# Kernel optimization log

Hardware: AMD Instinct MI355X
Metric: run time of the kernel (lower is better)

The kernel has to match this reference:

```python
import math
import jax, jax.numpy as jnp
from jax import lax
import numpy as np

D_MODEL = 1024
BATCH = 32
SEQ = 256
DEPTH = 2
DEC_BATCH = 4
DEC_SEQ = 4096

GRID_W = 64
CHUNK = 64
SUB = 16
EPS = 1e-6
D_FF = 2816
N_DIR = 2
N_BRANCH = 3
M_HEADS = 4
M_DK = 64
M_DV = 128
G_HEADS = 4
G_DK = 64
G_DV = 128
G_RANK = 16
G_TEMP = 16.0
H_HEADS = 4
H_DE = 64
H_DV = 128
MIX_W = 512

IN_SIZES = (
    M_HEADS * M_DK, M_HEADS * M_DK, M_HEADS * M_DV, M_HEADS * M_DV, N_DIR * 2 * M_HEADS,
    G_HEADS * G_DK, G_HEADS * G_DK, G_HEADS * G_DV, G_HEADS * G_DV, N_DIR * G_RANK,
    H_HEADS * H_DE, N_DIR * H_HEADS * H_DE, H_HEADS * H_DV, H_HEADS * H_DV,
    N_BRANCH * D_MODEL,
)
IN_COLS = sum(IN_SIZES)


def rmsnorm(x, w):
    x32 = x.astype(jnp.float32)
    y = x32 * lax.rsqrt(jnp.mean(x32 * x32, axis=-1, keepdims=True) + EPS)
    return y.astype(x.dtype) * w


def head_rmsnorm(x, w, n_heads):
    b, t, wd = x.shape
    xh = x.reshape(b, t, n_heads, wd // n_heads).astype(jnp.float32)
    xh = xh * lax.rsqrt(jnp.mean(xh * xh, axis=-1, keepdims=True) + EPS)
    return xh.reshape(b, t, wd) * w.astype(jnp.float32)


def to_heads(x, n_heads):
    b, t, _ = x.shape
    return x.reshape(b, t, n_heads, -1).transpose(0, 2, 1, 3)


def from_heads(x):
    b, h, t, d = x.shape
    return x.transpose(0, 2, 1, 3).reshape(b, t, h * d)


def dir_stack(fwd, bwd):
    return jnp.concatenate([fwd, jnp.flip(bwd, axis=2)], axis=1)


def dir_merge(o, n_heads):
    return o[:, :n_heads] + jnp.flip(o[:, n_heads:], axis=2)


def to_chunks(x):
    b, h, t = x.shape[:3]
    x = x.reshape(b, h, t // CHUNK, CHUNK, *x.shape[3:])
    return jnp.moveaxis(x, 2, 0)


def from_chunks(y):
    y = jnp.moveaxis(y, 0, 2)
    b, h, n, l = y.shape[:4]
    return y.reshape(b, h, n * l, *y.shape[4:])


def gated_linear_scan(q, k, v, log_a, s0):
    nb = CHUNK // SUB
    tri = jnp.tril(jnp.ones((SUB, SUB), bool))
    blk_lower = jnp.tril(jnp.ones((nb, nb), bool), -1)

    def step(s, inp):
        qc, kc, vc, la = inp
        b, h, l, dk = qc.shape
        dv = vc.shape[-1]
        g = jnp.cumsum(la, axis=2)
        o_inter = jnp.einsum('bhld,bhde->bhle', qc * jnp.exp(g), s)
        qs = qc.reshape(b, h, nb, SUB, dk)
        ks = kc.reshape(b, h, nb, SUB, dk)
        gs = g.reshape(b, h, nb, SUB, dk)
        vs = vc.reshape(b, h, nb, SUB, dv)
        g_end = gs[:, :, :, -1]
        q_off = qs[:, :, :, None] * jnp.exp(jnp.minimum(gs[:, :, :, None] - g_end[:, :, None, :, None], 0.0))
        k_off = ks * jnp.exp(g_end[:, :, :, None] - gs)
        a_off = jnp.einsum('bhijtd,bhjsd->bhijts', q_off, k_off) * blk_lower[:, :, None, None]
        o_off = jnp.einsum('bhijts,bhjse->bhite', a_off, vs)
        decay = jnp.exp(jnp.minimum(gs[:, :, :, :, None] - gs[:, :, :, None, :], 0.0))
        a_diag = jnp.einsum('bhntd,bhntsd,bhnsd->bhnts', qs, decay, ks) * tri
        o_diag = jnp.einsum('bhnts,bhnse->bhnte', a_diag, vs)
        o = o_inter + (o_off + o_diag).reshape(b, h, l, dv)
        g_last = g[:, :, -1]
        s_new = jnp.exp(g_last)[..., None] * s + jnp.einsum(
            'bhld,bhle->bhde', kc * jnp.exp(g_last[:, :, None] - g), vc)
        return s_new, o

    s_fin, o = lax.scan(step, s0, (to_chunks(q), to_chunks(k), to_chunks(v), to_chunks(log_a)))
    return from_chunks(o), s_fin


def mlstm_scan(q, k, v, log_i, log_f, c0, n0, m0):
    tri = jnp.tril(jnp.ones((CHUNK, CHUNK), bool))

    def step(carry, inp):
        c, n, m = carry
        qc, kc, vc, lic, lfc = inp
        b = jnp.cumsum(lfc, axis=-1)
        d = jnp.where(tri, b[..., :, None] - b[..., None, :] + lic[..., None, :], -jnp.inf)
        inter = b + m[..., None]
        m_t = jnp.maximum(inter, jnp.max(d, axis=-1))
        w = jnp.exp(d - m_t[..., None])
        sc = jnp.einsum('bhtd,bhsd->bhts', qc, kc) * w
        e_inter = jnp.exp(inter - m_t)
        num = jnp.einsum('bhts,bhse->bhte', sc, vc) + e_inter[..., None] * jnp.einsum('bhtd,bhde->bhte', qc, c)
        den = jnp.sum(sc, axis=-1) + e_inter * jnp.einsum('bhtd,bhd->bht', qc, n)
        h = num / jnp.maximum(jnp.abs(den), jnp.exp(-m_t))[..., None]
        b_last = b[..., -1]
        lw = b_last[..., None] - b + lic
        m_new = jnp.maximum(b_last + m, jnp.max(lw, axis=-1))
        ws = jnp.exp(lw - m_new[..., None])
        dec = jnp.exp(b_last + m - m_new)
        c_new = dec[..., None, None] * c + jnp.einsum('bhs,bhsd,bhse->bhde', ws, kc, vc)
        n_new = dec[..., None] * n + jnp.einsum('bhs,bhsd->bhd', ws, kc)
        return (c_new, n_new, m_new), h

    (c1, n1, m1), h = lax.scan(step, (c0, n0, m0), (to_chunks(q), to_chunks(k), to_chunks(v),
                                                  to_chunks(log_i), to_chunks(log_f)))
    return from_chunks(h), (c1, n1, m1)


def swiglu(h, w_in, w_out):
    gate, up = jnp.split(jnp.einsum('btd,df->btf', h, w_in), 2, axis=-1)
    return jnp.einsum('btf,fd->btd', jax.nn.silu(gate) * up, w_out)


def grid_position(n_tokens):
    rows = n_tokens // GRID_W
    quarter = D_MODEL // 4
    freqs = jnp.exp(-math.log(10000.0) * jnp.arange(quarter, dtype=jnp.float32) / quarter)
    r = jnp.arange(rows, dtype=jnp.float32)[:, None] * freqs
    cl = jnp.arange(GRID_W, dtype=jnp.float32)[:, None] * freqs
    r_emb = jnp.concatenate([jnp.sin(r), jnp.cos(r)], axis=-1)
    c_emb = jnp.concatenate([jnp.sin(cl), jnp.cos(cl)], axis=-1)
    emb = jnp.concatenate([jnp.broadcast_to(r_emb[:, None], (rows, GRID_W, D_MODEL // 2)),
                           jnp.broadcast_to(c_emb[None], (rows, GRID_W, D_MODEL // 2))], axis=-1)
    return emb.reshape(rows * GRID_W, D_MODEL)


def mixer(h, st, w_in, gate_bias_m, gla_w_up, gla_b, lb, head_norm, w_branch, w_out):
    f32 = jnp.float32
    b, t, _ = h.shape
    proj = jnp.einsum('btd,dc->btc', h, w_in).astype(f32)
    split_at = [int(s) for s in np.cumsum(IN_SIZES)[:-1]]
    (mq, mk, mv, mo, mif, gq, gk, gv, gr, glr, hq, hf, hv, hg, mg) = jnp.split(proj, split_at, axis=-1)
    c0, n0, m0, sg0, sh0 = [s.astype(f32) for s in st]

    q = to_heads(mq, M_HEADS) * (M_DK ** -0.5)
    k = to_heads(mk, M_HEADS)
    v = to_heads(mv, M_HEADS)
    gates = mif.reshape(b, t, N_DIR, 2, M_HEADS) + gate_bias_m.astype(f32)
    log_i = gates[:, :, :, 0].transpose(0, 2, 3, 1)
    log_f = jax.nn.log_sigmoid(gates[:, :, :, 1]).transpose(0, 2, 3, 1)
    h_m, (c1, n1, m1) = mlstm_scan(dir_stack(q, q), dir_stack(k, k), dir_stack(v, v),
                                   dir_stack(log_i[:, 0], log_i[:, 1]), dir_stack(log_f[:, 0], log_f[:, 1]),
                                   c0, n0, m0)
    y_m = jax.nn.sigmoid(mo) * head_rmsnorm(from_heads(dir_merge(h_m, M_HEADS)), head_norm[0], M_HEADS)

    q = to_heads(gq, G_HEADS) * (G_DK ** -0.5)
    k = to_heads(gk, G_HEADS)
    v = to_heads(gv, G_HEADS)
    la = jax.nn.log_sigmoid(jnp.einsum('btzr,zrc->btzc', glr.reshape(b, t, N_DIR, G_RANK), gla_w_up.astype(f32))
                            + gla_b.astype(f32)) / G_TEMP
    o_g, sg1 = gated_linear_scan(dir_stack(q, q), dir_stack(k, k), dir_stack(v, v),
                                 dir_stack(to_heads(la[:, :, 0], G_HEADS), to_heads(la[:, :, 1], G_HEADS)), sg0)
    y_g = jax.nn.silu(gr) * head_rmsnorm(from_heads(dir_merge(o_g, G_HEADS)), head_norm[1], G_HEADS)

    z = hf.reshape(b, t, N_DIR, H_HEADS * H_DE)
    lb = lb.astype(f32)
    log_fh = jnp.log(lb + (1.0 - lb) * jax.nn.sigmoid(z))
    key_h = (1.0 - lb) * jax.nn.sigmoid(-z)
    q = to_heads(hq, H_HEADS)
    i_v = to_heads(jax.nn.silu(hv), H_HEADS)
    o_h, sh1 = gated_linear_scan(dir_stack(q, q),
                                 dir_stack(to_heads(key_h[:, :, 0], H_HEADS), to_heads(key_h[:, :, 1], H_HEADS)),
                                 dir_stack(i_v, i_v),
                                 dir_stack(to_heads(log_fh[:, :, 0], H_HEADS), to_heads(log_fh[:, :, 1], H_HEADS)),
                                 sh0)
    y_h = jax.nn.silu(hg) * head_rmsnorm(from_heads(dir_merge(o_h, H_HEADS)), head_norm[2], H_HEADS)

    ys = jnp.stack([y_m, y_g, y_h], axis=2).astype(h.dtype)
    branch = jnp.einsum('btnc,ncd->btnd', ys, w_branch)
    merge_gate = jax.nn.sigmoid(mg).reshape(b, t, N_BRANCH, D_MODEL).astype(h.dtype)
    out = jnp.einsum('btd,de->bte', jnp.sum(merge_gate * branch, axis=2), w_out)
    return out.astype(h.dtype), (c1, n1, m1, sg1, sh1)


def trunk_layer(x, mod, pos, st, norm_pre, norm_post, w_ffn_in, w_ffn_out, w_in, gate_bias_m,
                gla_w_up, gla_b, lb, head_norm, w_branch, w_out):
    md = [mod[:, :, i] for i in range(9)]

    def modulate(x_, i, j):
        return rmsnorm(x_, norm_pre[j]) * (1.0 + md[i + 1]) + md[i]

    h = modulate(x, 0, 0)
    x = x + 0.5 * md[2] * rmsnorm(swiglu(h, w_ffn_in[0], w_ffn_out[0]), norm_post[0])
    h = modulate(x, 3, 1)
    if pos is not None:
        h = h + pos
    y, st = mixer(h, st, w_in, gate_bias_m, gla_w_up, gla_b, lb, head_norm, w_branch, w_out)
    x = x + md[5] * rmsnorm(y, norm_post[1])
    h = modulate(x, 6, 2)
    x = x + 0.5 * md[8] * rmsnorm(swiglu(h, w_ffn_in[1], w_ffn_out[1]), norm_post[2])
    return x, st


def setup_inputs(seed: int = 0) -> dict:
    key = jax.random.key(seed)
    ks = jax.random.split(key, 23)

    def nrm(k, shape, s):
        return jax.random.normal(k, shape, jnp.float32) * s

    gb = nrm(ks[16], (DEPTH, N_DIR, 2, M_HEADS), 1.0)
    mlstm_gate_bias = gb * jnp.array([0.1, 0.5], jnp.float32)[:, None] + jnp.array([0.0, 3.0], jnp.float32)[:, None]
    return {
        "x_prompt": nrm(ks[0], (BATCH, SEQ, D_MODEL), 1.0),
        "x_sample": nrm(ks[1], (DEC_BATCH, DEC_SEQ, D_MODEL), 1.0),
        "c": nrm(ks[2], (DEC_BATCH, D_MODEL), 1.0),
# ... rest of the reference not shown
```

## Files before the change

### kernel.hip

```cpp
#include <hip/hip_runtime.h>
#include <hip/hip_cooperative_groups.h>
#include <cstdio>
#include <cstdint>
namespace cg = cooperative_groups;

namespace pg8 {
#define PG8_LAS __attribute__((address_space(3)))
typedef unsigned short bf16_t;
typedef short bf16x8 __attribute__((ext_vector_type(8)));
typedef float f32x4 __attribute__((ext_vector_type(4)));
typedef unsigned u32x4 __attribute__((ext_vector_type(4)));
typedef unsigned u32x2 __attribute__((ext_vector_type(2)));
constexpr int BM = 256, BK = 64, HALF = 128, HTB = HALF * BK * 2, STAGE_BYTES = 8 * HTB, NXCD = 8, WGM = 8;

__host__ __device__ __forceinline__ int lds_byte(int r, int c) { const int st = (r >> 4) * 2 + (c >> 5), rr = r & 15, cc = c & 31, ob = rr * 64 + cc * 2; return st * 1024 + (ob ^ (((ob >> 9) & 1) << 5)); }
__host__ __device__ __forceinline__ void stage_rc(int b, int& R, int& C) { const int st = b / 1024, sb = b % 1024, swz = sb ^ (((sb >> 9) & 1) << 5); R = (st >> 1) * 16 + swz / 64; C = (st & 1) * 32 + (swz % 64) / 2; }
__host__ __device__ __forceinline__ int perm32(int rho) { const int n = rho >> 4, i = rho & 15; return 8 * (i >> 2) + 4 * n + (i & 3); }

struct Unit { int pm, pn; };
template <int M_, int N_, int K_, int LDA_, int LDB_> struct GemmT { const bf16_t* A; const bf16_t* Bt; static constexpr int M = M_, N = N_, K = K_, lda = LDA_, ldb = LDB_; };

template <int M_, int N_, int ADIV, int AMUL> struct StaticOrderT {
    static constexpr int nM = M_ / BM, nN = N_ / BM, nwg = nM * nN;
    int G, c;
    __device__ void init(int G_, int c_) { G = G_; c = c_; }
    __device__ __forceinline__ bool next(int i, Unit& u) const {
        const int L = i * G + c; if (L >= nwg) return false;
        int wgid = L; { constexpr int q = nwg / NXCD, r = nwg % NXCD; const int xcd = wgid % NXCD, off = wgid / NXCD; wgid = (xcd < r ? xcd * (q + 1) : r * (q + 1) + (xcd - r) * q) + off; }
        constexpr int nig = WGM * nN; const int gid = wgid / nig, fm = gid * WGM, gsz = (nM - fm) < WGM ? (nM - fm) : WGM;
        u.pm = fm + ((wgid % nig) % gsz); u.pn = (wgid % nig) / gsz; return true;
    }
    __device__ __forceinline__ int a_off(const Unit& u) const { return ADIV > 0 ? (u.pn / (ADIV > 0 ? ADIV : 1)) * AMUL : 0; }
    __device__ __forceinline__ void a_ready(const Unit&) const {}
    __device__ __forceinline__ void done(const Unit&) const {}
};

template <class GT, class Epi, class Sched, bool ALIGN_EPI = false, bool SP2 = false>
__device__ __forceinline__ void gemm_phase(PG8_LAS unsigned char* lds, const GT g, const Sched& S, const Epi& E) {
    int tid_ = threadIdx.x; asm volatile("" : "+v"(tid_));
    const int tid = tid_, wid = __builtin_amdgcn_readfirstlane(tid >> 6), lane = tid & 63, wr = wid >> 2, wc = wid & 3, fr = lane & 15, fq = lane >> 4;
    constexpr int K = GT::K, nt = K / BK;
    unsigned voffA[2], voffB[2];
#pragma unroll
    for (int i = 0; i < 2; ++i) { int R, C; stage_rc(tid * 16 + i * 8192, R, C); const int Rb = Epi::PERM ? ((R & ~31) + perm32(R & 31)) : R;
        voffA[i] = (unsigned)(R * GT::lda + C) * 2u; voffB[i] = (unsigned)(Rb * GT::ldb + C) * 2u; }
    constexpr size_t kstep = (size_t)(BK * 2);
    constexpr size_t hstepA = (size_t)HALF * GT::lda * 2, hstepB = (size_t)HALF * GT::ldb * 2;
    constexpr size_t tstepA = 2 * hstepA, tstepB = 2 * hstepB;
    const unsigned ldsw = (unsigned)wid * 1024u;
    const int aoff = lds_byte(wr * 64 + fr, fq * 8), boff = lds_byte(wc * 32 + fr, fq * 8);
#define PG8_SA(b, h) (((b) * 2 + (h)) * HTB)
#define PG8_SB(b, h) ((4 + (b) * 2 + (h)) * HTB)
#define PG8_STAGE(bufoff, gbase, voff) do { _Pragma("unroll") for (int _i = 0; _i < 2; ++_i) \
        __builtin_amdgcn_global_load_lds((const unsigned*)((const char*)(gbase) + (voff)[_i]), (PG8_LAS unsigned*)(lds + (bufoff) + ldsw + _i * 8192), 16, 0, 0); } while (0)
#define PG8_LDA(dst, b, h) do { _Pragma("unroll") for (int m = 0; m < 4; ++m) _Pragma("unroll") for (int k = 0; k < 2; ++k) dst[m][k] = *(const PG8_LAS bf16x8*)(lds + PG8_SA(b, h) + aoff + m * 2048 + k * 1024); } while (0)
#define PG8_LDB(dst, b, h) do { _Pragma("unroll") for (int n = 0; n < 2; ++n) _Pragma("unroll") for (int k = 0; k < 2; ++k) dst[n][k] = *(const PG8_LAS bf16x8*)(lds + PG8_SB(b, h) + boff + n * 2048 + k * 1024); } while (0)
#define PG8_MMA(ai, bj, At, Bt) do { __builtin_amdgcn_s_setprio(1); _Pragma("unroll") for (int m = 0; m < 4; ++m) _Pragma("unroll") for (int n = 0; n < 2; ++n) _Pragma("unroll") for (int k = 0; k < 2; ++k) \
        acc[ai][bj][m][n] = __builtin_amdgcn_mfma_f32_16x16x32_bf16(Bt[n][k], At[m][k], acc[ai][bj][m][n], 0, 0, 0); __builtin_amdgcn_s_setprio(0); } while (0)
#define PG8_WAIT_V(n) asm volatile("s_waitcnt vmcnt(" #n ")" ::: "memory")
#define PG8_WAIT_L(n) asm volatile("s_waitcnt lgkmcnt(" #n ")" ::: "memory")
#define PG8_BAR __builtin_amdgcn_s_barrier()
#define PG8_SCHED __builtin_amdgcn_sched_barrier(0)
    Unit cur, nxt; int ui = 0;
    if (!S.next(0, cur)) return;
    f32x4 acc[2][2][4][2];
#pragma unroll
    for (int a = 0; a < 2; ++a)
#pragma unroll
        for (int b = 0; b < 2; ++b)
#pragma unroll
            for (int m = 0; m < 4; ++m)
#pragma unroll
                for (int n = 0; n < 2; ++n) acc[a][b][m][n] = (f32x4){0.f, 0.f, 0.f, 0.f};
    bf16x8 At[4][2], B0[2][2], B1[2][2];
    const char* cA = (const char*)g.A + (size_t)cur.pm * tstepA + (size_t)S.a_off(cur) * 2; const char* cB = (const char*)g.Bt + (size_t)cur.pn * tstepB;
    S.a_ready(cur);
    if constexpr (SP2) {
        PG8_STAGE(PG8_SB(0, 0), cB, voffB); PG8_STAGE(PG8_SB(0, 1), cB + hstepB, voffB); PG8_STAGE(PG8_SA(0, 0), cA, voffA); PG8_STAGE(PG8_SA(0, 1), cA + hstepA, voffA);
        if (wr == 1) PG8_BAR;
        PG8_WAIT_V(2); PG8_BAR;
        PG8_STAGE(PG8_SB(1, 0), cB + kstep, voffB); PG8_STAGE(PG8_SA(1, 0), cA + kstep, voffA); PG8_STAGE(PG8_SB(1, 1), cB + hstepB + kstep, voffB);
        PG8_WAIT_V(6); PG8_BAR;
    } else {
        PG8_STAGE(PG8_SB(0, 0), cB, voffB); PG8_STAGE(PG8_SA(0, 0), cA, voffA); PG8_STAGE(PG8_SB(0, 1), cB + hstepB, voffB); PG8_STAGE(PG8_SA(0, 1), cA + hstepA, voffA);
        if (wr == 1) PG8_BAR;
        PG8_WAIT_V(4); PG8_BAR;
        PG8_STAGE(PG8_SB(1, 0), cB + kstep, voffB); PG8_STAGE(PG8_SA(1, 0), cA + kstep, voffA); PG8_STAGE(PG8_SB(1, 1), cB + hstepB + kstep, voffB);
        PG8_WAIT_V(6); PG8_BAR;
    }
    for (;;) {
        const bool has_next = S.next(ui + 1, nxt);
        const char* nA = has_next ? (const char*)g.A + (size_t)nxt.pm * tstepA + (size_t)S.a_off(nxt) * 2 : cA; const char* nB = has_next ? (const char*)g.Bt + (size_t)nxt.pn * tstepB : cB;
        for (int t = 0; t < nt; t += 2) {
            const bool last = (t == nt - 2);
            const char* a1 = cA + (size_t)(t + 1) * kstep;
            const char* a2 = last ? nA : cA + (size_t)(t + 2) * kstep; const char* b2 = last ? nB : cB + (size_t)(t + 2) * kstep;
            const char* a3 = a2 + kstep; const char* b3 = b2 + kstep;
            if (last && has_next) S.a_ready(nxt);
            if constexpr (SP2) {
            PG8_LDB(B0, 0, 0); PG8_LDB(B1, 0, 1); PG8_SCHED; PG8_LDA(At, 0, 0); PG8_STAGE(PG8_SA(1, 1), a1 + hstepA, voffA);
            PG8_WAIT_V(8); PG8_WAIT_L(0); PG8_BAR; PG8_MMA(0, 0, At, B0); PG8_MMA(0, 1, At, B1); PG8_BAR; PG8_SCHED;
            PG8_LDA(At, 0, 1); PG8_STAGE(PG8_SB(0, 0), b2, voffB); PG8_STAGE(PG8_SB(0, 1), b2 + hstepB, voffB); PG8_STAGE(PG8_SA(0, 0), a2, voffA);
            PG8_WAIT_V(8); PG8_WAIT_L(0); PG8_BAR; PG8_MMA(1, 0, At, B0); PG8_MMA(1, 1, At, B1); PG8_BAR; PG8_SCHED;
            PG8_LDB(B0, 1, 0); PG8_LDB(B1, 1, 1); PG8_SCHED; PG8_LDA(At, 1, 0); PG8_STAGE(PG8_SA(0, 1), a2 + hstepA, voffA);
            PG8_WAIT_V(8); PG8_WAIT_L(0); PG8_BAR; PG8_MMA(0, 0, At, B0); PG8_MMA(0, 1, At, B1); PG8_BAR; PG8_SCHED;
            PG8_LDA(At, 1, 1); PG8_STAGE(PG8_SB(1, 0), b3, voffB); PG8_STAGE(PG8_SB(1, 1), b3 + hstepB, voffB); PG8_STAGE(PG8_SA(1, 0), a3, voffA);
            PG8_WAIT_V(8); PG8_WAIT_L(0); PG8_BAR; PG8_MMA(1, 0, At, B0); PG8_MMA(1, 1, At, B1); PG8_BAR; PG8_SCHED;
            } else {
            PG8_LDB(B0, 0, 0); PG8_SCHED; PG8_LDA(At, 0, 0); PG8_STAGE(PG8_SA(1, 1), a1 + hstepA, voffA);
            PG8_WAIT_L(8); PG8_BAR; PG8_WAIT_L(0); PG8_MMA(0, 0, At, B0); PG8_BAR; PG8_SCHED;
            PG8_LDB(B1, 0, 1); PG8_STAGE(PG8_SB(0, 0), b2, voffB);
            PG8_BAR; PG8_WAIT_L(0); PG8_MMA(0, 1, At, B1); PG8_BAR;
            PG8_LDA(At, 0, 1); PG8_STAGE(PG8_SA(0, 0), a2, voffA);
            PG8_BAR; PG8_WAIT_L(0); PG8_MMA(1, 0, At, B0); PG8_BAR; PG8_SCHED;
            PG8_STAGE(PG8_SB(0, 1), b2 + hstepB, voffB);
            PG8_WAIT_V(6); PG8_BAR; PG8_MMA(1, 1, At, B1); PG8_BAR;
            PG8_LDB(B0, 1, 0); PG8_SCHED; PG8_LDA(At, 1, 0); PG8_STAGE(PG8_SA(0, 1), a2 + hstepA, voffA);
            PG8_WAIT_L(8); PG8_BAR; PG8_WAIT_L(0); PG8_MMA(0, 0, At, B0); PG8_BAR; PG8_SCHED;
            PG8_LDB(B1, 1, 1); PG8_STAGE(PG8_SB(1, 0), b3, voffB);
            PG8_BAR; PG8_WAIT_L(0); PG8_MMA(0, 1, At, B1); PG8_BAR;
            PG8_LDA(At, 1, 1); PG8_STAGE(PG8_SA(1, 0), a3, voffA);
            PG8_BAR; PG8_WAIT_L(0); PG8_MMA(1, 0, At, B0); PG8_BAR; PG8_SCHED;
            PG8_STAGE(PG8_SB(1, 1), b3 + hstepB, voffB);
            PG8_WAIT_V(6); PG8_BAR; PG8_MMA(1, 1, At, B1); PG8_BAR;
            }
        }
        if constexpr (ALIGN_EPI) { if (wr == 0) PG8_BAR; }
        if constexpr (!Epi::AFTER_DRAIN) { E(acc, cur, wr, wc, fr, fq); S.done(cur); }
        if (!has_next) break;
#pragma unroll
        for (int a = 0; a < 2; ++a)
#pragma unroll
            for (int b = 0; b < 2; ++b)
#pragma unroll
                for (int m = 0; m < 4; ++m)
#pragma unroll
                    for (int n = 0; n < 2; ++n) acc[a][b][m][n] = (f32x4){0.f, 0.f, 0.f, 0.f};
        cur = nxt; cA = nA; cB = nB; ++ui;
        if constexpr (ALIGN_EPI) { if (wr == 1) PG8_BAR; }
    }
    PG8_WAIT_V(0);
    if constexpr (!ALIGN_EPI) { if (wr == 0) PG8_BAR; }
    PG8_BAR;
    if constexpr (Epi::AFTER_DRAIN) { E.fused(acc, cur, wr, wc, fr, fq, lds, wid, lane); S.done(cur); }
#undef PG8_SA
// ... 71 lines not shown

__device__ __forceinline__ XcdBarrier xcd_barrier_post(unsigned* bar, volatile LAS unsigned* st) {
    XcdBarrier b; b.bar = bar; b.x = xb_xcc_id(); b.st = st;
    if (threadIdx.x == 0) (void)xb_add(&bar[XB_XCNT(b.x)], 1u);
    return b;
}
__device__ __forceinline__ void xcd_barrier_complete(unsigned* bar, unsigned x, unsigned& nloc, unsigned& nx) {
    const unsigned G = gridDim.x * gridDim.y * gridDim.z;
    unsigned sum, cnt, mine, sp = 0u;
    for (;;) {
        sum = 0u; cnt = 0u; mine = 0u;
#pragma unroll
        for (unsigned j = 0; j < 16; ++j) { const unsigned c = xb_ld(&bar[XB_XCNT(j)]); sum += c; cnt += (c > 0u) ? 1u : 0u; mine = (j == x) ? c : mine; }
        if (sum == G) break;
        __builtin_amdgcn_s_sleep(1);
        if ((++sp & 255u) == 0u) { if (xb_ld(&bar[XB_TMO])) break; if (sp > XB_SPIN_CAP) { atomicAdd(&bar[XB_TMO], 1u); break; } }
    }
    nloc = mine > 0u ? mine : 1u; nx = cnt > 0u ? cnt : 1u;
}

__device__ __attribute__((noinline)) void xcd_barrier_ni(unsigned* bar_, unsigned st_off) {
    XcdBarrier b; b.bar = bar_; b.x = xb_xcc_id(); b.st = (volatile LAS unsigned*)(size_t)st_off;
    asm volatile("s_waitcnt vmcnt(0)" ::: "memory");
    __syncthreads();
    if (threadIdx.x == 0) {
        unsigned* bar = b.bar;
        __builtin_amdgcn_s_waitcnt(0);
        unsigned nloc = b.st[0], nx = b.st[1];
        if (nloc == 0u) { xcd_barrier_complete(bar, b.x, nloc, nx); b.st[0] = nloc; b.st[1] = nx; }
        const unsigned old = xb_add(&bar[XB_XSUB(b.x)], 1u);
        const unsigned gen = old / nloc;
        if (old + 1u == (gen + 1u) * nloc) {
            __builtin_amdgcn_fence(__ATOMIC_RELEASE, "agent");
            asm volatile("s_waitcnt vmcnt(0)" ::: "memory");
            const unsigned og = xb_add(&bar[XB_TOP], 1u);
            const unsigned tg = og / nx;
            if (og + 1u == (tg + 1u) * nx) xb_add(&bar[XB_TOPGEN], 1u);
            else XB_SPIN(xb_ld(&bar[XB_TOPGEN]) == tg, bar);
            __builtin_amdgcn_fence(__ATOMIC_ACQUIRE, "agent");
            xb_add(&bar[XB_XGEN(b.x)], 1u);
            asm volatile("s_waitcnt vmcnt(0)" ::: "memory");
        } else {
            XB_SPIN(xb_ld(&bar[XB_XGEN(b.x)]) == gen, bar);
            __builtin_amdgcn_fence(__ATOMIC_ACQUIRE, "agent");
            asm volatile("s_waitcnt vmcnt(0)" ::: "memory");
        }
    }
    __syncthreads();
}


struct EpiBf16 {
    static constexpr bool PERM = true, AFTER_DRAIN = false;
    bf16_t* O; int ldc;
    __device__ __forceinline__ void operator()(const f32x4 (&acc)[2][2][4][2], const pg8::Unit& u, int wr, int wc, int fr, int fq) const {
        const int row0 = u.pm * 256 + wr * 64 + fr, col0 = u.pn * 256 + wc * 32 + 8 * fq;
#pragma unroll
        for (int ai = 0; ai < 2; ++ai)
#pragma unroll
            for (int m = 0; m < 4; ++m) { bf16_t* rowp = O + (size_t)(row0 + ai * 128 + m * 16) * ldc + col0;
#pragma unroll
                for (int bj = 0; bj < 2; ++bj) { const f32x4 v0 = acc[ai][bj][m][0], v1 = acc[ai][bj][m][1];
                    u32x4 w; w.x = pk2(v0[0], v0[1]); w.y = pk2(v0[2], v0[3]); w.z = pk2(v1[0], v1[1]); w.w = pk2(v1[2], v1[3]);
                    *(u32x4*)(rowp + bj * 128) = w; } }
    }
};
struct EpiGateMul {
    static constexpr bool PERM = true, AFTER_DRAIN = false;
    bf16_t* O; int ldc;
    __device__ __forceinline__ void operator()(const f32x4 (&acc)[2][2][4][2], const pg8::Unit& u, int wr, int wc, int fr, int fq) const {
        const int row0 = u.pm * 256 + wr * 64 + fr, col0 = u.pn * 256 + wc * 32 + 8 * fq;
#pragma unroll
        for (int ai = 0; ai < 2; ++ai)
#pragma unroll
            for (int m = 0; m < 4; ++m) { bf16_t* rowp = O + (size_t)(row0 + ai * 128 + m * 16) * ldc + col0;
#pragma unroll
                for (int bj = 0; bj < 2; ++bj) { const f32x4 v0 = acc[ai][bj][m][0], v1 = acc[ai][bj][m][1];
                    const u32x4 b = *(const u32x4*)(rowp + bj * 128);
                    u32x4 w; w.x = pk2(sigmoidf_(v0[0]) * bflo(b.x), sigmoidf_(v0[1]) * bfhi(b.x)); w.y = pk2(sigmoidf_(v0[2]) * bflo(b.y), sigmoidf_(v0[3]) * bfhi(b.y));
                    w.z = pk2(sigmoidf_(v1[0]) * bflo(b.z), sigmoidf_(v1[1]) * bfhi(b.z)); w.w = pk2(sigmoidf_(v1[2]) * bflo(b.w), sigmoidf_(v1[3]) * bfhi(b.w));
                    *(u32x4*)(rowp + bj * 128) = w; } }
    }
};
struct EpiSwiGLU {
    static constexpr bool PERM = true, AFTER_DRAIN = false;
    bf16_t* H; int ldh;
    __device__ __forceinline__ void operator()(const f32x4 (&acc)[2][2][4][2], const pg8::Unit& u, int wr, int wc, int fr, int fq) const {
        const int row0 = u.pm * 256 + wr * 64 + fr, col0 = (u.pn * 256 + wc * 32 + 8 * fq) >> 1;
#pragma unroll
        for (int ai = 0; ai < 2; ++ai)
#pragma unroll
            for (int m = 0; m < 4; ++m) { bf16_t* rowp = H + (size_t)(row0 + ai * 128 + m * 16) * ldh + col0;
#pragma unroll
                for (int bj = 0; bj < 2; ++bj) { const f32x4 g = acc[ai][bj][m][0], up = acc[ai][bj][m][1];
                    u32x2 w; w.x = pk2(siluf_(g[0]) * up[0], siluf_(g[1]) * up[1]); w.y = pk2(siluf_(g[2]) * up[2], siluf_(g[3]) * up[3]);
                    *(u32x2*)(rowp + bj * 64) = w; } }
    }
};
struct EpiF32 {
    static constexpr bool PERM = false, AFTER_DRAIN = false;
    float* Y; int ldc;
    __device__ __forceinline__ void operator()(const f32x4 (&acc)[2][2][4][2], const pg8::Unit& u, int wr, int wc, int fr, int fq) const {
        const int row0 = u.pm * 256 + wr * 64 + fr, col0 = u.pn * 256 + wc * 32 + 4 * fq;
#pragma unroll
        for (int ai = 0; ai < 2; ++ai)
#pragma unroll
            for (int m = 0; m < 4; ++m) { float* rowp = Y + (size_t)(row0 + ai * 128 + m * 16) * ldc + col0;
#pragma unroll
                for (int bj = 0; bj < 2; ++bj)
#pragma unroll
                    for (int n = 0; n < 2; ++n) *(f32x4*)(rowp + bj * 128 + n * 16) = acc[ai][bj][m][n]; }
    }
};
// ... 18 lines not shown
    unsigned char* wb = a.ws + WS_W;
    constexpr int I_FI = 16 * 176, I_FO = 44 * 32, I_IN = 16 * 250, I_BR = 8 * 32, I_OU = 16 * 32;
    constexpr int NITEMS = 2 * I_FI + 2 * I_FO + I_IN + 3 * I_BR + I_OU;
    for (int it = gw; it < NITEMS; it += NGW) {
        int r = it;
        if (r < 2 * I_FI) { const int f = r / I_FI; r -= f * I_FI; bf16_t* dst = (bf16_t*)(wb + W_FFIN) + (size_t)f * NFF2 * D;
            transpose_item(inp(a, I_WFIN) + (size_t)(l * 2 + f) * D * NFF2, D, NFF2, scr, r, lane,
                [=](int n, int k, u32x4 o) { const int h = n < DFF ? n : n - DFF; const int row = 8 * (h >> 2) + (n < DFF ? 0 : 4) + (h & 3); *(u32x4*)(dst + (size_t)row * D + k) = o; });
            continue; }
        r -= 2 * I_FI;
        if (r < 2 * I_FO) { const int f = r / I_FO; r -= f * I_FO; bf16_t* dst = (bf16_t*)(wb + W_FFOUT) + (size_t)f * D * DFF;
            transpose_item(inp(a, I_WFOUT) + (size_t)(l * 2 + f) * DFF * D, DFF, D, scr, r, lane,
                [=](int n, int k, u32x4 o) { *(u32x4*)(dst + (size_t)n * DFF + k) = o; });
            continue; }
        r -= 2 * I_FO;
        if (r < I_IN) { bf16_t* dp = (bf16_t*)(wb + W_P); bf16_t* dm = (bf16_t*)(wb + W_MG);
            transpose_item(inp(a, I_WIN) + (size_t)l * D * INC, D, INC, scr, r, lane,
                [=](int n, int k, u32x4 o) { if (n < PREAL) *(u32x4*)(dp + (size_t)n * D + k) = o; else *(u32x4*)(dm + (size_t)(n - PREAL) * D + k) = o; });
            continue; }
        r -= I_IN;
        if (r < 3 * I_BR) { const int nb = r / I_BR; r -= nb * I_BR; bf16_t* dst = (bf16_t*)(wb + W_B) + (size_t)nb * 1024 * 512;
            transpose_item(inp(a, I_WBR) + (size_t)(l * 3 + nb) * 512 * D, 512, D, scr, r, lane,
                [=](int n, int k, u32x4 o) { *(u32x4*)(dst + (size_t)n * 512 + k) = o; });
            continue; }
        r -= 3 * I_BR;
        { bf16_t* dst = (bf16_t*)(wb + W_O3);
            transpose_item(inp(a, I_WOUT) + (size_t)l * D * D, D, D, scr, r, lane,
                [=](int n, int k, u32x4 o) { bf16_t* p = dst + (size_t)n * 3072 + k; *(u32x4*)p = o; *(u32x4*)(p + 1024) = o; *(u32x4*)(p + 2048) = o; }); }
    }
    { u32x4* z = (u32x4*)((bf16_t*)(wb + W_P) + (size_t)PREAL * D); const int nz = (PN - PREAL) * D * 2 / 16;
      for (int i = gw * 64 + lane; i < nz; i += NGW * 64) z[i] = (u32x4){0u, 0u, 0u, 0u}; }
}

__device__ __forceinline__ void ada_partial(const Args& a, int gw, int NGW, int lane) {
    float* modp = (float*)(a.ws + WS_MODP);
    for (int it = gw; it < 2 * 144 * 8; it += NGW) {
        const int ks = it & 7, cgp = (it >> 3) % 144, l = it / (8 * 144);
        const int col = cgp * 64 + lane;
        const float* w = inp(a, I_WADA) + ((size_t)l * D + ks * 128) * 9216 + col;
        float acc[5] = {0.f, 0.f, 0.f, 0.f, 0.f};
#pragma unroll 4
        for (int k = 0; k < 128; ++k) { const float wv = w[(size_t)k * 9216]; const int kk = ks * 128 + k;
            acc[0] += siluf_(inp(a, I_CCTX)[kk]) * wv;
#pragma unroll
            for (int i = 0; i < 4; ++i) acc[1 + i] += siluf_(inp(a, I_C)[i * D + kk]) * wv; }
#pragma unroll
        for (int i = 0; i < 5; ++i) modp[((size_t)(ks * 2 + l) * 5 + i) * 9216 + col] = acc[i];
    }
}

struct RowOp { int src_input, has_y; float coef; const float* npost; const float* mdg_base; int has_xn; const float* npre; const float* md_base; int si; int add_pos; };
template <int NR>
__device__ __forceinline__ void rowwise(const Args& a, const RowOp& op, const int (&rs)[NR], int lane) {
    f32x4 v[NR][4]; u32x2 yb[NR][4]; float* xd[NR]; bool lat[NR]; int cv[NR];
#pragma unroll
    for (int q = 0; q < NR; ++q) { const int r = rs[q]; lat[q] = r < MLAT; cv[q] = lat[q] ? 1 + (r >> 12) : 0;
        const float* xs = op.src_input ? (lat[q] ? inp(a, I_XS) + (size_t)r * D : inp(a, I_XP) + (size_t)(r - MLAT) * D)
                                       : (lat[q] ? a.out + OFF_YS + (size_t)r * D : a.out + OFF_YP + (size_t)(r - MLAT) * D);
        xd[q] = lat[q] ? a.out + OFF_YS + (size_t)r * D : a.out + OFF_YP + (size_t)(r - MLAT) * D;
#pragma unroll
        for (int j = 0; j < 4; ++j) v[q][j] = *(const f32x4*)(xs + 4 * lane + 256 * j);
        if (op.has_y) { const bf16_t* yr = (const bf16_t*)(a.ws + WS_A) + (size_t)r * D;
#pragma unroll
            for (int j = 0; j < 4; ++j) yb[q][j] = *(const u32x2*)(yr + 4 * lane + 256 * j); } }
#pragma unroll
    for (int q = 0; q < NR; ++q) { const int r = rs[q];
        if (op.has_y) {
            f32x4 y[4]; float ss = 0.f;
#pragma unroll
            for (int j = 0; j < 4; ++j) { y[j] = (f32x4){bflo(yb[q][j].x), bfhi(yb[q][j].x), bflo(yb[q][j].y), bfhi(yb[q][j].y)}; ss += (y[j].x * y[j].x + y[j].y * y[j].y) + (y[j].z * y[j].z + y[j].w * y[j].w); }
            const float rr = rsqrtf(wave_sum(ss) * (1.f / D) + EPSN) * op.coef;
            const float* gp = op.mdg_base + (size_t)cv[q] * 9216;
#pragma unroll
            for (int j = 0; j < 4; ++j) { const f32x4 w = *(const f32x4*)(op.npost + 4 * lane + 256 * j), gg = *(const f32x4*)(gp + 4 * lane + 256 * j);
                v[q][j] = v[q][j] + gg * (y[j] * rr) * w; *(f32x4*)(xd[q] + 4 * lane + 256 * j) = v[q][j]; }
        }
        if (op.has_xn) {
            float ss = 0.f;
#pragma unroll
            for (int j = 0; j < 4; ++j) ss += (v[q][j].x * v[q][j].x + v[q][j].y * v[q][j].y) + (v[q][j].z * v[q][j].z + v[q][j].w * v[q][j].w);
            const float rr = rsqrtf(wave_sum(ss) * (1.f / D) + EPSN);
            const float* sh = op.md_base + (size_t)cv[q] * 9216 + (size_t)op.si * D; const float* sc = sh + D;
            const float* pos = (const float*)(a.ws + WS_POS); const int t = r & 4095;
            bf16_t* xo = (bf16_t*)(a.ws + WS_XN) + (size_t)r * D;
#pragma unroll
            for (int j = 0; j < 4; ++j) { const int c = 4 * lane + 256 * j; const f32x4 w = *(const f32x4*)(op.npre + c), s1 = *(const f32x4*)(sc + c), s0 = *(const f32x4*)(sh + c);
                f32x4 o = (v[q][j] * rr) * w * (s1 + 1.0f) + s0;
                if (op.add_pos && lat[q]) { const float* pp = (c < 512) ? pos + (size_t)(t >> 6) * 512 + c : pos + (size_t)(t & 63) * 512 + (c - 512); o = o + *(const f32x4*)pp; }
                u32x2 pk; pk.x = pk2(o.x, o.y); pk.y = pk2(o.z, o.w); *(u32x2*)(xo + c) = pk; }
        }
    }
}
__device__ __forceinline__ void rowwise_all(const Args& a, const RowOp& op, int gw, int NGW, int lane) {
    int r = gw;
    for (; r + NGW < MTOT; r += 2 * NGW) { const int rs[2] = {r, r + NGW}; rowwise<2>(a, op, rs, lane); }
    if (r < MTOT) { const int rs[1] = {r}; rowwise<1>(a, op, rs, lane); }
}

constexpr int C_MQ = 0, C_MK = 256, C_MV = 512, C_MO = 1024, C_MIF = 1536, C_GQ = 1552, C_GK = 1808, C_GV = 2064, C_GR = 2576, C_GLR = 3088, C_HQ = 3120, C_HF = 3376, C_HV = 3888, C_HG = 4400;

struct ItemInfo { int br, dir, head, seq, c, T, NC; };
__device__ __forceinline__ ItemInfo item_info(int g, int it) { ItemInfo I; const int hdb = it % 24, cgl = it / 24; I.br = hdb >> 3; I.dir = (hdb >> 2) & 1; I.head = hdb & 3;
    I.T = g < 2 ? 4096 : 256; I.NC = I.T >> 6; I.seq = cgl / I.NC; I.c = cgl % I.NC; return I; }
__device__ __forceinline__ int item_row(const ItemInfo& I, int s) { const int tau = I.c * 64 + s; return I.seq * I.T + (I.dir ? I.T - 1 - tau : tau); }
__device__ __forceinline__ float lb_of(const Args& a, int l, int ch) { if (l == 0) return 0.f; const float g0 = inp(a, I_HGAM)[ch], g1 = inp(a, I_HGAM)[256 + ch]; return 1.0f / (1.0f + expf(g0 - g1)); }

template <bool NEEDQ>
__device__ __forceinline__ void load_gated(const Args& a, const bf16_t* P, const ItemInfo& I, int l, int d, int sg, float (&qv)[8], float (&kv)[8], float (&la)[8]) {
    const int ch = I.head * 64 + d;
    if (I.br == 1) {
        float wup[16];
        const float* wp = inp(a, I_GWUP) + ((size_t)(l * 2 + I.dir) * 16) * 256 + ch;
#pragma unroll
        for (int r = 0; r < 16; ++r) wup[r] = wp[r * 256];
        const float gb = inp(a, I_GLB)[(l * 2 + I.dir) * 256 + ch];
#pragma unroll
        for (int i = 0; i < 8; ++i) { const bf16_t* pr = P + (size_t)item_row(I, 8 * sg + i) * PN;
            const u32x4 g0 = *(const u32x4*)(pr + C_GLR + I.dir * 16), g1 = *(const u32x4*)(pr + C_GLR + I.dir * 16 + 8);
            float z = gb;
            z += bflo(g0.x) * wup[0] + bfhi(g0.x) * wup[1] + bflo(g0.y) * wup[2] + bfhi(g0.y) * wup[3] + bflo(g0.z) * wup[4] + bfhi(g0.z) * wup[5] + bflo(g0.w) * wup[6] + bfhi(g0.w) * wup[7];
            z += bflo(g1.x) * wup[8] + bfhi(g1.x) * wup[9] + bflo(g1.y) * wup[10] + bfhi(g1.y) * wup[11] + bflo(g1.z) * wup[12] + bfhi(g1.z) * wup[13] + bflo(g1.w) * wup[14] + bfhi(g1.w) * wup[15];
            la[i] = logsigf_(z) * (1.0f / 16.0f);
            if (NEEDQ) qv[i] = bf2f(pr[C_GQ + ch]) * 0.125f; kv[i] = bf2f(pr[C_GK + ch]); }
// ... 238 lines not shown
        for (int i = 0; i < 8; ++i) { const int s = 8 * sg + i; XA[s * 136 + 64 + d] = (bf16_t)f2bf(qv[i] * EI[s]); }
        LDS_WAIT(); __syncthreads();
    }
    f32x4 accd[4];
#pragma unroll
    for (int nt = 0; nt < 4; ++nt) accd[nt] = (f32x4){0.f, 0.f, 0.f, 0.f};
#pragma unroll
    for (int ks = 0; ks < 4; ++ks) { const bf16x8 av = ldfrag(YV, 136, 16 * sg, 32 * ks, lane);
        bf16x8 ad = av; if (I.br == 0) ad = ldfrag(YV, 136, 128, 32 * ks, lane);
#pragma unroll
        for (int nt = 0; nt < 4; ++nt) { const bf16x8 bx = ldfrag(XA, 136, 16 * nt, 32 * ks, lane);
            acc[nt] = __builtin_amdgcn_mfma_f32_16x16x32_bf16(av, bx, acc[nt], 0, 0, 0);
            if (I.br == 0) accd[nt] = __builtin_amdgcn_mfma_f32_16x16x32_bf16(ad, bx, accd[nt], 0, 0, 0); } }
    const int ecol = I.br * 512 + I.head * 128 + 16 * sg + 4 * (lane >> 4);
#pragma unroll
    for (int nt = 0; nt < 4; ++nt) { const int t = 16 * nt + (lane & 15); f32x4 o = acc[nt];
        if (I.br == 0) { const float den = __shfl(accd[nt][0], lane & 15); const float dn = fmaxf(fabsf(den), __expf(-MT[t])); o = o * (1.0f / dn); }
        u32x2 w; w.x = pk2(o[0], o[1]); w.y = pk2(o[2], o[3]);
        *(u32x2*)(Od + (size_t)item_row(I, t) * 1536 + ecol) = w; }
    __syncthreads();
}

__device__ __forceinline__ void headnorm_row(const Args& a, int l, int g, int lr, int lane) {
    const bf16_t* P = (const bf16_t*)(a.ws + WS_BIG) + (size_t)lr * PN;
    bf16_t* of = (bf16_t*)(a.ws + WS_A) + ((size_t)g * GROWS + lr) * 1536; const bf16_t* ob = (const bf16_t*)(a.ws + WS_BIG + BIG_OB) + (size_t)lr * 1536;
#pragma unroll
    for (int br = 0; br < 3; ++br) { const int c = br * 512 + 8 * lane;
        const u32x4 f = *(const u32x4*)(of + c), b = *(const u32x4*)(ob + c);
        float o[8] = {bflo(f.x) + bflo(b.x), bfhi(f.x) + bfhi(b.x), bflo(f.y) + bflo(b.y), bfhi(f.y) + bfhi(b.y), bflo(f.z) + bflo(b.z), bfhi(f.z) + bfhi(b.z), bflo(f.w) + bflo(b.w), bfhi(f.w) + bfhi(b.w)};
        float ss = 0.f;
#pragma unroll
        for (int i = 0; i < 8; ++i) ss += o[i] * o[i];
        ss += __shfl_xor(ss, 1); ss += __shfl_xor(ss, 2); ss += __shfl_xor(ss, 4); ss += __shfl_xor(ss, 8);
        const float rr = rsqrtf(ss * (1.0f / 128.0f) + EPSN);
        const u32x4 gt = *(const u32x4*)(P + (br == 0 ? C_MO : (br == 1 ? C_GR : C_HG)) + 8 * lane);
        const float gv[8] = {bflo(gt.x), bfhi(gt.x), bflo(gt.y), bfhi(gt.y), bflo(gt.z), bfhi(gt.z), bflo(gt.w), bfhi(gt.w)};
        const float* hn = inp(a, I_HN) + (size_t)(l * 3 + br) * 512 + 8 * lane;
        const f32x4 h0 = *(const f32x4*)hn, h1 = *(const f32x4*)(hn + 4); const float hw[8] = {h0.x, h0.y, h0.z, h0.w, h1.x, h1.y, h1.z, h1.w};
        float y[8];
#pragma unroll
        for (int i = 0; i < 8; ++i) { const float gg = br == 0 ? sigmoidf_(gv[i]) : siluf_(gv[i]); y[i] = gg * (o[i] * rr) * hw[i]; }
        u32x4 w; w.x = pk2(y[0], y[1]); w.y = pk2(y[2], y[3]); w.z = pk2(y[4], y[5]); w.w = pk2(y[6], y[7]); *(u32x4*)(of + c) = w; }
}

#ifndef REP_S1
#define REP_S1 1
#endif
#ifndef REP_S3
#define REP_S3 1
#endif
#ifndef REP_G
#define REP_G 1
#endif
template <int M_, int N_, int K_, int LDA_, int LDB_, int ADIV, int AMUL, class Epi>
__device__ __forceinline__ void run_gemm(LAS unsigned char* lds, const bf16_t* A, const bf16_t* Bt, const Epi& E) {
    typedef pg8::GemmT<M_, N_, K_, LDA_, LDB_> GT; GT g{A, Bt}; pg8::StaticOrderT<M_, N_, ADIV, AMUL> S; S.init((int)gridDim.x, (int)blockIdx.x);
    pg8::gemm_phase<GT, Epi, pg8::StaticOrderT<M_, N_, ADIV, AMUL>, true, true>((PG8_LAS unsigned char*)lds, g, S, E);
}

__global__ void __launch_bounds__(512, 2) mk_fwd(Args a) {
    extern __shared__ __attribute__((aligned(16))) unsigned char lds_raw[];
    LAS unsigned char* lds = (LAS unsigned char*)lds_raw;
    cg::grid_group grid = cg::this_grid();
    for (int u = threadIdx.x; u < (LDS_BYTES - 131072) / 4; u += 512) ((LAS unsigned*)(lds + 131072))[u] = 0u;
    __syncthreads();
    (void)xcd_barrier_post((unsigned*)a.ws, (volatile LAS unsigned*)(lds + 131072 + 352));
    const int tid = threadIdx.x, lane = tid & 63, wave = __builtin_amdgcn_readfirstlane(tid >> 6);
    const int G = gridDim.x, gw = blockIdx.x * 8 + wave, NGW = G * 8;
    unsigned char* ws = a.ws;
    float* mod = (float*)(ws + WS_MOD);

#ifndef SKIP_PRO
    convert_weights(a, lds, 0, gw, NGW, lane, wave);
    ada_partial(a, gw, NGW, lane);
    { float* pos = (float*)(ws + WS_POS);
      for (int i = blockIdx.x * 512 + tid; i < 64 * 512; i += G * 512) { const int v = i >> 9, j = i & 511, fi = j & 255;
          const float fr = expf((-9.210340371976184f * (float)fi) / 256.0f); const float ang = (float)v * fr; pos[i] = j < 256 ? sinf(ang) : cosf(ang); } }
    grid.sync();
    { const float* modp = (const float*)(ws + WS_MODP);
      for (int i = blockIdx.x * 512 + tid; i < 2 * 5 * 9216; i += G * 512) { const int col = i % 9216, l = i / (5 * 9216); float s = inp(a, I_BADA)[l * 9216 + col];
#pragma unroll
          for (int ks = 0; ks < 8; ++ks) s += modp[(size_t)ks * (2 * 5 * 9216) + i]; mod[i] = s; } }
    xcd_barrier_ni((unsigned*)a.ws, 131072 + 352);
    { RowOp op{}; op.src_input = 1; op.has_y = 0; op.has_xn = 1; op.npre = inp(a, I_NPRE); op.md_base = mod; op.si = 0; op.add_pos = 0;
      rowwise_all(a, op, gw, NGW, lane); }
    xcd_barrier_ni((unsigned*)a.ws, 131072 + 352);
#endif

    for (int l = 0; l < 2; ++l) {
        for (int st = 0; st < 25; ++st) {
            int tid = threadIdx.x; asm volatile("" : "+v"(tid));
            const int lane = tid & 63, wave = __builtin_amdgcn_readfirstlane(tid >> 6), gw = blockIdx.x * 8 + wave;
            unsigned char* ws = a.ws; asm volatile("" : "+s"(ws));
            float* mod = (float*)(ws + WS_MOD); const float* modl = mod + (size_t)l * 5 * 9216;
            bf16_t* XN = (bf16_t*)(ws + WS_XN); bf16_t* BIG = (bf16_t*)(ws + WS_BIG); float* Y = (float*)(ws + WS_A); bf16_t* YS = (bf16_t*)(ws + WS_A);
            unsigned char* wb = ws + WS_W; const int G = gridDim.x, NGW = G * 8;
            const int kind = (st == 0 || st == 22) ? 0 : (st == 1 || st == 20 || st == 23) ? 1 : (st == 2 || st == 21 || st == 24) ? 2 : (st == 18) ? 3 : (st == 19) ? 4 : 5 + ((st - 3) % 5);
            const int g = (st >= 3 && st < 18) ? (st - 3) / 5 : 0;
            switch (kind) {
            case 0: {
#ifndef SKIP_G0
                const int f = st == 0 ? 0 : 1; EpiSwiGLU E{BIG, DFF};
                for (int rep = 0; rep < REP_G; ++rep) run_gemm<MTOT, NFF2, D, D, D, 0, 0>(lds, XN, (const bf16_t*)(wb + W_FFIN) + (size_t)f * NFF2 * D, E);
#endif
                break; }
            case 1: {
#ifndef SKIP_G1
                EpiBf16 E{(bf16_t*)Y, D};
                for (int rep = 0; rep < REP_G; ++rep)
                if (st == 20) run_gemm<MTOT, D, 3072, 3072, 3072, 0, 0>(lds, BIG, (const bf16_t*)(wb + W_O3), E);
                else run_gemm<MTOT, D, DFF, DFF, DFF, 0, 0>(lds, BIG, (const bf16_t*)(wb + W_FFOUT) + (size_t)(st == 1 ? 0 : 1) * D * DFF, E);
#endif
                break; }
            case 2: {
#ifndef SKIP_ROW
                RowOp op{}; op.has_y = 1; op.mdg_base = modl + (st == 2 ? 2 : st == 21 ? 5 : 8) * D; op.coef = st == 21 ? 1.0f : 0.5f;
                op.npost = inp(a, I_NPOST) + (size_t)(l * 3 + (st == 2 ? 0 : st == 21 ? 1 : 2)) * D; op.src_input = (l == 0 && st == 2) ? 1 : 0;
                if (st == 2) { op.has_xn = 1; op.npre = inp(a, I_NPRE) + (size_t)(l * 3 + 1) * D; op.md_base = modl; op.si = 3; op.add_pos = 1; }
                else if (st == 21) { op.has_xn = 1; op.npre = inp(a, I_NPRE) + (size_t)(l * 3 + 2) * D; op.md_base = modl; op.si = 6; op.add_pos = 0; }
                else { op.has_xn = (l == 0) ? 1 : 0; op.npre = inp(a, I_NPRE) + (size_t)3 * D; op.md_base = mod + (size_t)5 * 9216; op.si = 0; op.add_pos = 0; }
                rowwise_all(a, op, gw, NGW, lane);
                if (st == 24 && l == 0) { __syncthreads(); convert_weights(a, lds, 1, gw, NGW, lane, wave); }
#endif
                break; }
            case 3: {
#ifndef SKIP_G3
                EpiBf16 E{BIG, 3072};
                for (int rep = 0; rep < REP_G; ++rep) run_gemm<MTOT, 3072, 512, 1536, 512, 4, 512>(lds, YS, (const bf16_t*)(wb + W_B), E);
#endif
                break; }
            case 4: {
#ifndef SKIP_G4
                EpiGateMul E{BIG, 3072};
                run_gemm<MTOT, MGN, D, D, D, 0, 0>(lds, XN, (const bf16_t*)(wb + W_MG), E);
#endif
                break; }
            case 5: {
#ifndef SKIP_G3
                EpiBf16 E{BIG, PN};
                for (int rep = 0; rep < REP_G; ++rep) run_gemm<GROWS, PN, D, D, D, 0, 0>(lds, XN + (size_t)g * GROWS * D, (const bf16_t*)(wb + W_P), E);
#endif
                break; }
            case 6: {
#ifndef SKIP_S1
                for (int rep = 0; rep < REP_S1; ++rep) for (int it = blockIdx.x; it < 3072; it += G) scan_s1(a, lds, l, g, it);
#endif
                break; }
            case 7: {
#ifndef SKIP_S2
                scan_s2(a, l, g);
#endif
                break; }
            case 8: {
#ifndef SKIP_S3
                for (int rep = 0; rep < REP_S3; ++rep) for (int it = blockIdx.x; it < 3072; it += G) scan_s3(a, lds, l, g, it);
#endif
                break; }
            default: {
#ifndef SKIP_HN
                for (int lr = gw; lr < GROWS; lr += NGW) headnorm_row(a, l, g, lr, lane);
#endif
                break; }
            }
            xcd_barrier_ni((unsigned*)a.ws, 131072 + 352);
#ifdef EXTRA_SYNC
            xcd_barrier_ni((unsigned*)a.ws, 131072 + 352);
#endif
        }
    }
}

extern "C" void kernel_launch(void* const* d_in, const int* in_sizes, int n_in, void* d_out, int out_size, void* d_ws, size_t ws_size, hipStream_t stream) {
    static int grid = 0;
    if (grid == 0) {
        if (n_in != 23 || ws_size < WS_END) { fprintf(stderr, "kernel_launch: unexpected n_in %d / ws_size %zu (need %zu)\n", n_in, ws_size, (size_t)WS_END); grid = -1; return; }
        int dev = 0, cus = 0, per_cu = 0;
        hipGetDevice(&dev); hipDeviceGetAttribute(&cus, hipDeviceAttributeMultiprocessorCount, dev);
        hipFuncSetAttribute((const void*)mk_fwd, hipFuncAttributeMaxDynamicSharedMemorySize, LDS_BYTES);
        hipOccupancyMaxActiveBlocksPerMultiprocessor(&per_cu, (const void*)mk_fwd, 512, LDS_BYTES);
        (void)hipGetLastError();
        if (per_cu < 1) per_cu = 1;
        grid = cus;
    }
    if (grid < 0) return;
    if (hipMemsetAsync(d_ws, 0, 16384, stream) != hipSuccess) { fprintf(stderr, "memset failed\n"); return; }
    Args a{};
    for (int i = 0; i < 23; ++i) a.in[i] = (const float*)d_in[i];
    a.out = (float*)d_out; a.ws = (unsigned char*)d_ws;
    void* args[] = {&a};
    hipError_t e = hipLaunchCooperativeKernel((const void*)mk_fwd, dim3(grid), dim3(512), args, LDS_BYTES, stream);
    if (e != hipSuccess) fprintf(stderr, "cooperative launch failed: %s (grid %d)\n", hipGetErrorString(e), grid);
}
```

Baseline: 5.565 ms.

## Split-K the D-wide output GEMMs in two and sum partials in rowwise pass

The GEMMs that project back to the model width (FFN down-projection and the 3-branch output projection) now split K into two halves. Each half is a separate column-tile unit writing its own bf16 partial buffer, which doubles the number of work units for these N=1024 GEMMs. The following rowwise normalisation pass reads both partial buffers and adds them. This targets poor workgroup utilisation on GEMMs with only four column tiles. In exchange it writes and reads an extra full-size bf16 activation buffer and rounds each partial sum to bf16 before adding.

New measurement: 5.530 ms. Within noise of the previous version (-0.6%).

```diff
diff --git a/kernel.hip b/kernel.hip
--- a/kernel.hip
+++ b/kernel.hip
@@ -20,7 +20,7 @@
 struct Unit { int pm, pn; };
 template <int M_, int N_, int K_, int LDA_, int LDB_> struct GemmT { const bf16_t* A; const bf16_t* Bt; static constexpr int M = M_, N = N_, K = K_, lda = LDA_, ldb = LDB_; };
 
-template <int M_, int N_, int ADIV, int AMUL> struct StaticOrderT {
+template <int M_, int N_, int ADIV, int AMUL, int KS = 1> struct StaticOrderT {
     static constexpr int nM = M_ / BM, nN = N_ / BM, nwg = nM * nN;
     int G, c;
     __device__ void init(int G_, int c_) { G = G_; c = c_; }
@@ -31,6 +31,8 @@
         u.pm = fm + ((wgid % nig) % gsz); u.pn = (wgid % nig) / gsz; return true;
     }
     __device__ __forceinline__ int a_off(const Unit& u) const { return ADIV > 0 ? (u.pn / (ADIV > 0 ? ADIV : 1)) * AMUL : 0; }
+    __device__ __forceinline__ int b_tile(const Unit& u) const { return KS > 1 ? u.pn % (nN / KS) : u.pn; }
+    __device__ __forceinline__ int b_koff(const Unit& u) const { return KS > 1 ? (u.pn / (nN / KS)) * AMUL : 0; }
     __device__ __forceinline__ void a_ready(const Unit&) const {}
     __device__ __forceinline__ void done(const Unit&) const {}
 };
@@ -73,7 +75,7 @@
 #pragma unroll
                 for (int n = 0; n < 2; ++n) acc[a][b][m][n] = (f32x4){0.f, 0.f, 0.f, 0.f};
     bf16x8 At[4][2], B0[2][2], B1[2][2];
-    const char* cA = (const char*)g.A + (size_t)cur.pm * tstepA + (size_t)S.a_off(cur) * 2; const char* cB = (const char*)g.Bt + (size_t)cur.pn * tstepB;
+    const char* cA = (const char*)g.A + (size_t)cur.pm * tstepA + (size_t)S.a_off(cur) * 2; const char* cB = (const char*)g.Bt + (size_t)S.b_tile(cur) * tstepB + (size_t)S.b_koff(cur) * 2;
     S.a_ready(cur);
     if constexpr (SP2) {
         PG8_STAGE(PG8_SB(0, 0), cB, voffB); PG8_STAGE(PG8_SB(0, 1), cB + hstepB, voffB); PG8_STAGE(PG8_SA(0, 0), cA, voffA); PG8_STAGE(PG8_SA(0, 1), cA + hstepA, voffA);
@@ -90,7 +92,7 @@
     }
     for (;;) {
         const bool has_next = S.next(ui + 1, nxt);
-        const char* nA = has_next ? (const char*)g.A + (size_t)nxt.pm * tstepA + (size_t)S.a_off(nxt) * 2 : cA; const char* nB = has_next ? (const char*)g.Bt + (size_t)nxt.pn * tstepB : cB;
+        const char* nA = has_next ? (const char*)g.A + (size_t)nxt.pm * tstepA + (size_t)S.a_off(nxt) * 2 : cA; const char* nB = has_next ? (const char*)g.Bt + (size_t)S.b_tile(nxt) * tstepB + (size_t)S.b_koff(nxt) * 2 : cB;
         for (int t = 0; t < nt; t += 2) {
             const bool last = (t == nt - 2);
             const char* a1 = cA + (size_t)(t + 1) * kstep;
@@ -268,13 +270,14 @@
 
 struct EpiBf16 {
     static constexpr bool PERM = true, AFTER_DRAIN = false;
-    bf16_t* O; int ldc;
+    bf16_t* O; int ldc; int nsplit; size_t sstride;
     __device__ __forceinline__ void operator()(const f32x4 (&acc)[2][2][4][2], const pg8::Unit& u, int wr, int wc, int fr, int fq) const {
-        const int row0 = u.pm * 256 + wr * 64 + fr, col0 = u.pn * 256 + wc * 32 + 8 * fq;
+        int pn = u.pn; bf16_t* Ob = O; if (nsplit) { Ob += (size_t)(pn / nsplit) * sstride; pn = pn % nsplit; }
+        const int row0 = u.pm * 256 + wr * 64 + fr, col0 = pn * 256 + wc * 32 + 8 * fq;
 #pragma unroll
         for (int ai = 0; ai < 2; ++ai)
 #pragma unroll
-            for (int m = 0; m < 4; ++m) { bf16_t* rowp = O + (size_t)(row0 + ai * 128 + m * 16) * ldc + col0;
+            for (int m = 0; m < 4; ++m) { bf16_t* rowp = Ob + (size_t)(row0 + ai * 128 + m * 16) * ldc + col0;
 #pragma unroll
                 for (int bj = 0; bj < 2; ++bj) { const f32x4 v0 = acc[ai][bj][m][0], v1 = acc[ai][bj][m][1];
                     u32x4 w; w.x = pk2(v0[0], v0[1]); w.y = pk2(v0[2], v0[3]); w.z = pk2(v1[0], v1[1]); w.w = pk2(v1[2], v1[3]);
@@ -399,7 +402,7 @@
 struct RowOp { int src_input, has_y; float coef; const float* npost; const float* mdg_base; int has_xn; const float* npre; const float* md_base; int si; int add_pos; };
 template <int NR>
 __device__ __forceinline__ void rowwise(const Args& a, const RowOp& op, const int (&rs)[NR], int lane) {
-    f32x4 v[NR][4]; u32x2 yb[NR][4]; float* xd[NR]; bool lat[NR]; int cv[NR];
+    f32x4 v[NR][4]; u32x2 yb[NR][4], yb2[NR][4]; float* xd[NR]; bool lat[NR]; int cv[NR];
 #pragma unroll
     for (int q = 0; q < NR; ++q) { const int r = rs[q]; lat[q] = r < MLAT; cv[q] = lat[q] ? 1 + (r >> 12) : 0;
         const float* xs = op.src_input ? (lat[q] ? inp(a, I_XS) + (size_t)r * D : inp(a, I_XP) + (size_t)(r - MLAT) * D)
@@ -409,13 +412,13 @@
         for (int j = 0; j < 4; ++j) v[q][j] = *(const f32x4*)(xs + 4 * lane + 256 * j);
         if (op.has_y) { const bf16_t* yr = (const bf16_t*)(a.ws + WS_A) + (size_t)r * D;
 #pragma unroll
-            for (int j = 0; j < 4; ++j) yb[q][j] = *(const u32x2*)(yr + 4 * lane + 256 * j); } }
+            for (int j = 0; j < 4; ++j) { yb[q][j] = *(const u32x2*)(yr + 4 * lane + 256 * j); yb2[q][j] = *(const u32x2*)(yr + (size_t)MTOT * D + 4 * lane + 256 * j); } } }
 #pragma unroll
     for (int q = 0; q < NR; ++q) { const int r = rs[q];
         if (op.has_y) {
             f32x4 y[4]; float ss = 0.f;
 #pragma unroll
-            for (int j = 0; j < 4; ++j) { y[j] = (f32x4){bflo(yb[q][j].x), bfhi(yb[q][j].x), bflo(yb[q][j].y), bfhi(yb[q][j].y)}; ss += (y[j].x * y[j].x + y[j].y * y[j].y) + (y[j].z * y[j].z + y[j].w * y[j].w); }
+            for (int j = 0; j < 4; ++j) { y[j] = (f32x4){bflo(yb[q][j].x) + bflo(yb2[q][j].x), bfhi(yb[q][j].x) + bfhi(yb2[q][j].x), bflo(yb[q][j].y) + bflo(yb2[q][j].y), bfhi(yb[q][j].y) + bfhi(yb2[q][j].y)}; ss += (y[j].x * y[j].x + y[j].y * y[j].y) + (y[j].z * y[j].z + y[j].w * y[j].w); }
             const float rr = rsqrtf(wave_sum(ss) * (1.f / D) + EPSN) * op.coef;
             const float* gp = op.mdg_base + (size_t)cv[q] * 9216;
 #pragma unroll
@@ -760,10 +763,10 @@
 #ifndef REP_G
 #define REP_G 1
 #endif
-template <int M_, int N_, int K_, int LDA_, int LDB_, int ADIV, int AMUL, class Epi>
+template <int M_, int N_, int K_, int LDA_, int LDB_, int ADIV, int AMUL, int KS, class Epi>
 __device__ __forceinline__ void run_gemm(LAS unsigned char* lds, const bf16_t* A, const bf16_t* Bt, const Epi& E) {
-    typedef pg8::GemmT<M_, N_, K_, LDA_, LDB_> GT; GT g{A, Bt}; pg8::StaticOrderT<M_, N_, ADIV, AMUL> S; S.init((int)gridDim.x, (int)blockIdx.x);
-    pg8::gemm_phase<GT, Epi, pg8::StaticOrderT<M_, N_, ADIV, AMUL>, true, true>((PG8_LAS unsigned char*)lds, g, S, E);
+    typedef pg8::GemmT<M_, N_, K_, LDA_, LDB_> GT; GT g{A, Bt}; typedef pg8::StaticOrderT<M_, N_, ADIV, AMUL, KS> SO; SO S; S.init((int)gridDim.x, (int)blockIdx.x);
+    pg8::gemm_phase<GT, Epi, SO, true, true>((PG8_LAS unsigned char*)lds, g, S, E);
 }
 
 __global__ void __launch_bounds__(512, 2) mk_fwd(Args a) {
@@ -809,15 +812,15 @@
             case 0: {
 #ifndef SKIP_G0
                 const int f = st == 0 ? 0 : 1; EpiSwiGLU E{BIG, DFF};
-                for (int rep = 0; rep < REP_G; ++rep) run_gemm<MTOT, NFF2, D, D, D, 0, 0>(lds, XN, (const bf16_t*)(wb + W_FFIN) + (size_t)f * NFF2 * D, E);
+                for (int rep = 0; rep < REP_G; ++rep) run_gemm<MTOT, NFF2, D, D, D, 0, 0, 1>(lds, XN, (const bf16_t*)(wb + W_FFIN) + (size_t)f * NFF2 * D, E);
 #endif
                 break; }
             case 1: {
 #ifndef SKIP_G1
-                EpiBf16 E{(bf16_t*)Y, D};
+                EpiBf16 E{(bf16_t*)Y, D, 4, (size_t)MTOT * D};
                 for (int rep = 0; rep < REP_G; ++rep)
-                if (st == 20) run_gemm<MTOT, D, 3072, 3072, 3072, 0, 0>(lds, BIG, (const bf16_t*)(wb + W_O3), E);
-                else run_gemm<MTOT, D, DFF, DFF, DFF, 0, 0>(lds, BIG, (const bf16_t*)(wb + W_FFOUT) + (size_t)(st == 1 ? 0 : 1) * D * DFF, E);
+                if (st == 20) run_gemm<MTOT, 2 * D, 1536, 3072, 3072, 4, 1536, 2>(lds, BIG, (const bf16_t*)(wb + W_O3), E);
+                else run_gemm<MTOT, 2 * D, DFF / 2, DFF, DFF, 4, DFF / 2, 2>(lds, BIG, (const bf16_t*)(wb + W_FFOUT) + (size_t)(st == 1 ? 0 : 1) * D * DFF, E);
 #endif
                 break; }
             case 2: {
@@ -833,20 +836,20 @@
                 break; }
             case 3: {
 #ifndef SKIP_G3
-                EpiBf16 E{BIG, 3072};
-                for (int rep = 0; rep < REP_G; ++rep) run_gemm<MTOT, 3072, 512, 1536, 512, 4, 512>(lds, YS, (const bf16_t*)(wb + W_B), E);
+                EpiBf16 E{BIG, 3072, 0, 0};
+                for (int rep = 0; rep < REP_G; ++rep) run_gemm<MTOT, 3072, 512, 1536, 512, 4, 512, 1>(lds, YS, (const bf16_t*)(wb + W_B), E);
 #endif
                 break; }
             case 4: {
 #ifndef SKIP_G4
                 EpiGateMul E{BIG, 3072};
-                run_gemm<MTOT, MGN, D, D, D, 0, 0>(lds, XN, (const bf16_t*)(wb + W_MG), E);
+                run_gemm<MTOT, MGN, D, D, D, 0, 0, 1>(lds, XN, (const bf16_t*)(wb + W_MG), E);
 #endif
                 break; }
             case 5: {
 #ifndef SKIP_G3
-                EpiBf16 E{BIG, PN};
-                for (int rep = 0; rep < REP_G; ++rep) run_gemm<GROWS, PN, D, D, D, 0, 0>(lds, XN + (size_t)g * GROWS * D, (const bf16_t*)(wb + W_P), E);
+                EpiBf16 E{BIG, PN, 0, 0};
+                for (int rep = 0; rep < REP_G; ++rep) run_gemm<GROWS, PN, D, D, D, 0, 0, 1>(lds, XN + (size_t)g * GROWS * D, (const bf16_t*)(wb + W_P), E);
 #endif
                 break; }
             case 6: {
```
